# Kernel optimization log

Measured on AMD Instinct MI355X. Metric: run time of the kernel, lower is better.

The kernel has to match this reference:

```python
"""Hybrid chunk-causal streaming-encoder block (Hymba-style parallel head groups).

One trunk layer (DEPTH = 1), over all SEQ positions at once:
  mod  = SiLU(c) @ W_ada + b_ada -> adaLN (shift, scale, gate) for the mixer and the FFN sub-layer
  h    = RMSNorm(x) * (1 + scale) + shift
  P    = h @ W_in  (single combined input projection; columns partitioned as
         [conv B | conv C | conv h | MLA q-latent | MLA kv-latent | MLA rotary key])
  conv group : B * causal_depthwise_conv3(C * h_conv)           (D_MODEL/2 channels, 8 groups)
  MLA group  : multi-head latent attention, low-rank q and kv, decoupled rotary key,
               block-causal chunk mask (CHUNK = 64), swept in 128-query blocks
  x    = x + gate * W_out(concat(groupRMS(conv), groupRMS(MLA)))
  h2   = RMSNorm(x) * (1 + scale2) + shift2
  x    = x + gate2 * PEER(h2)   (product-key retrieval over 128^2 single-neuron experts)
  y    = RMSNorm(x)

Inputs: x (BATCH, SEQ, D_MODEL) f32, c (BATCH, D_MODEL) f32, per-layer weights with leading DEPTH axis.
Output: (BATCH, SEQ, D_MODEL).
"""
import jax, jax.numpy as jnp
from jax import lax
import numpy as np

D_MODEL = 2048
BATCH = 4
SEQ = 2048
DEPTH = 1

CHUNK = 64
Q_BLOCK = 128
D_CONV = D_MODEL // 2
CONV_GROUPS = 8
CONV_K = 3
QK_NOPE = 128
QK_ROPE = 64
V_HEAD = 128
MLA_HEADS = (D_MODEL // 2) // V_HEAD
D_ATTN_OUT = MLA_HEADS * V_HEAD
Q_LORA = D_MODEL // 4
KV_LORA = D_MODEL // 4
ROPE_THETA = 10000.0
D_MIX = D_CONV + D_ATTN_OUT
IN_SPLIT_SIZES = (D_CONV, D_CONV, D_CONV, Q_LORA, KV_LORA, QK_ROPE)
IN_COLS = sum(IN_SPLIT_SIZES)
PEER_HEADS = 8
PEER_N_KEYS = 128
PEER_N_EXPERTS = PEER_N_KEYS * PEER_N_KEYS
PEER_QDIM = 256
PEER_TOPK = 16
PEER_TOKEN_BLOCK = 128
N_MOD = 6
EPS = 1e-6
NEG_INF = -1e30


def rms_norm(x, g):
    x32 = x.astype(jnp.float32)
    y = x32 * lax.rsqrt(jnp.mean(x32 * x32, axis=-1, keepdims=True) + EPS)
    return (y * g.astype(jnp.float32)).astype(x.dtype)


def group_rms_norm(x, g, n_groups):
    shp = x.shape
    xg = x.reshape(shp[:-1] + (n_groups, shp[-1] // n_groups)).astype(jnp.float32)
    y = xg * lax.rsqrt(jnp.mean(xg * xg, axis=-1, keepdims=True) + EPS)
    return (y.reshape(shp) * g.astype(jnp.float32)).astype(x.dtype)


def rope_tables(seq, dim):
    inv = 1.0 / (ROPE_THETA ** (jnp.arange(0, dim, 2, dtype=jnp.float32) / dim))
    ang = jnp.arange(seq, dtype=jnp.float32)[:, None] * inv[None, :]
    return jnp.cos(ang), jnp.sin(ang)


def apply_rope(x, cos, sin):
    x32 = x.astype(jnp.float32)
    x1, x2 = jnp.split(x32, 2, axis=-1)
    out = jnp.concatenate([x1 * cos - x2 * sin, x2 * cos + x1 * sin], axis=-1)
    return out.astype(x.dtype)


def short_conv_mixer(b_gate, c_gate, h, conv_w):
    z = c_gate * h
    seq = z.shape[1]
    zp = jnp.pad(z, ((0, 0), (CONV_K - 1, 0), (0, 0)))
    y = conv_w[0] * zp[:, 0:seq]
    for k in range(1, CONV_K):
        y = y + conv_w[k] * zp[:, k:k + seq]
    return b_gate * y


def mla_attention(q_lat, kv_lat, k_rope_raw, g_q_lat, w_uq, g_kv_lat, w_ukv):
    bsz, seq, _ = q_lat.shape
    q = (rms_norm(q_lat, g_q_lat) @ w_uq).reshape(bsz, seq, MLA_HEADS, QK_NOPE + QK_ROPE)
    q_nope, q_rope = q[..., :QK_NOPE], q[..., QK_NOPE:]
    kv = (rms_norm(kv_lat, g_kv_lat) @ w_ukv).reshape(bsz, seq, MLA_HEADS, QK_NOPE + V_HEAD)
    k_nope, v = kv[..., :QK_NOPE], kv[..., QK_NOPE:]
    cos, sin = rope_tables(seq, QK_ROPE)
    q_rope = apply_rope(q_rope, cos[None, :, None, :], sin[None, :, None, :])
    k_rope = apply_rope(k_rope_raw, cos[None], sin[None])
    scale = (QK_NOPE + QK_ROPE) ** -0.5
    chunk_id = jnp.arange(seq) // CHUNK
    outs = []
    for blk in range(seq // Q_BLOCK):
        q0, q1 = blk * Q_BLOCK, (blk + 1) * Q_BLOCK
        s = (jnp.einsum('bqhd,bkhd->bhqk', q_nope[:, q0:q1], k_nope[:, :q1])
             + jnp.einsum('bqhr,bkr->bhqk', q_rope[:, q0:q1], k_rope[:, :q1])).astype(jnp.float32) * scale
        mask = chunk_id[None, :q1] <= chunk_id[q0:q1, None]
        s = jnp.where(mask, s, NEG_INF)
        p = jax.nn.softmax(s, axis=-1).astype(v.dtype)
        outs.append(jnp.einsum('bhqk,bkhd->bqhd', p, v[:, :q1]))
    o = jnp.concatenate(outs, axis=1)
    return o.reshape(bsz, seq, D_ATTN_OUT)


def peer_ffn(h, w_q, sub_keys, u_tab, v_tab):
    bsz, seq, d = h.shape
    q = (h @ w_q).reshape(bsz, seq, PEER_HEADS, 2, PEER_QDIM // 2)
    scores = jnp.einsum('bshpd,hpnd->bshpn', q, sub_keys).astype(jnp.float32)
    top_v, top_i = lax.top_k(scores, PEER_TOPK)
    cand = top_v[..., 0, :, None] + top_v[..., 1, None, :]
    cand = cand.reshape(bsz, seq, PEER_HEADS, PEER_TOPK * PEER_TOPK)
    best_v, best_i = lax.top_k(cand, PEER_TOPK)
    i1 = jnp.take_along_axis(top_i[..., 0, :], best_i // PEER_TOPK, axis=-1)
    i2 = jnp.take_along_axis(top_i[..., 1, :], best_i % PEER_TOPK, axis=-1)
    expert = i1 * PEER_N_KEYS + i2
    gate = jax.nn.softmax(best_v, axis=-1).astype(h.dtype)
    n_sel = PEER_HEADS * PEER_TOPK
    n_blk = (bsz * seq) // PEER_TOKEN_BLOCK
    hb = h.reshape(n_blk, PEER_TOKEN_BLOCK, d)
    eb = expert.reshape(n_blk, PEER_TOKEN_BLOCK, n_sel)
    gb = gate.reshape(n_blk, PEER_TOKEN_BLOCK, n_sel)

    def token_block(args):
        hx, ids, g = args
        u = u_tab[ids]
        a = jnp.einsum('td,tnd->tn', hx, u)
        act = jax.nn.gelu(a, approximate=False) * g
        return jnp.einsum('tn,tnd->td', act, v_tab[ids])

    out = lax.map(token_block, (hb, eb, gb))
    return out.reshape(bsz, seq, d)


def setup_inputs(seed: int = 0) -> dict:
    key = jax.random.key(seed)
    ks = jax.random.split(key, 20)
    f32 = jnp.float32
    nrm = lambda k, shape, s: jax.random.normal(k, shape, f32) * s
    gain = lambda k, shape: 1.0 + 0.02 * jax.random.normal(k, shape, f32)
    L = DEPTH
    return {
        'x': jax.random.normal(ks[0], (BATCH, SEQ, D_MODEL), f32),
        'c': jax.random.normal(ks[1], (BATCH, D_MODEL), f32),
        'w_ada': nrm(ks[2], (L, D_MODEL, N_MOD * D_MODEL), 0.5 * D_MODEL ** -0.5),
        'b_ada': nrm(ks[3], (L, N_MOD * D_MODEL), 0.02),
        'g_norm_mix': gain(ks[4], (L, D_MODEL)),
        'w_in': nrm(ks[5], (L, D_MODEL, IN_COLS), D_MODEL ** -0.5),
        'conv_w': nrm(ks[6], (L, CONV_K, D_CONV), CONV_K ** -0.5),
        'g_q_lat': gain(ks[7], (L, Q_LORA)),
        'w_uq': nrm(ks[8], (L, Q_LORA, MLA_HEADS * (QK_NOPE + QK_ROPE)), Q_LORA ** -0.5),
        'g_kv_lat': gain(ks[9], (L, KV_LORA)),
        'w_ukv': nrm(ks[10], (L, KV_LORA, MLA_HEADS * (QK_NOPE + V_HEAD)), KV_LORA ** -0.5),
        'g_out_conv': gain(ks[11], (L, D_CONV)),
        'g_out_attn': gain(ks[12], (L, D_ATTN_OUT)),
        'w_out': nrm(ks[13], (L, D_MIX, D_MODEL), D_MIX ** -0.5),
        'g_norm_ffn': gain(ks[14], (L, D_MODEL)),
        'peer_w_q': nrm(ks[15], (L, D_MODEL, PEER_HEADS * PEER_QDIM), D_MODEL ** -0.5),
        'peer_sub_keys': nrm(ks[16], (L, PEER_HEADS, 2, PEER_N_KEYS, PEER_QDIM // 2), (PEER_QDIM // 2) ** -0.5),
        'peer_u': nrm(ks[17], (L, PEER_N_EXPERTS, D_MODEL), D_MODEL ** -0.5),
        'peer_v': nrm(ks[18], (L, PEER_N_EXPERTS, D_MODEL), PEER_HEADS ** -0.5),
        'g_final': gain(ks[19], (D_MODEL,)),
    }


def reference(x, c, w_ada, b_ada, g_norm_mix, w_in, conv_w, g_q_lat, w_uq, g_kv_lat, w_ukv,
              g_out_conv, g_out_attn, w_out, g_norm_ffn, peer_w_q, peer_sub_keys, peer_u, peer_v, g_final):
    split_at = np.cumsum(IN_SPLIT_SIZES)[:-1].tolist()
    c_act = jax.nn.silu(c)
    for l in range(DEPTH):
        mod = c_act @ w_ada[l] + b_ada[l]
        sh_m, sc_m, gt_m, sh_f, sc_f, gt_f = [m[:, None, :] for m in jnp.split(mod, N_MOD, axis=-1)]
        h = rms_norm(x, g_norm_mix[l]) * (1 + sc_m) + sh_m
        proj = h @ w_in[l]
        b_g, c_g, h_c, q_lat, kv_lat, k_rope_raw = jnp.split(proj, split_at, axis=-1)
        conv_out = short_conv_mixer(b_g, c_g, h_c, conv_w[l])
        attn_out = mla_attention(q_lat, kv_lat, k_rope_raw, g_q_lat[l], w_uq[l],
                                 g_kv_lat[l], w_ukv[l])
        merged = jnp.concatenate([group_rms_norm(conv_out, g_out_conv[l], CONV_GROUPS),
                                  group_rms_norm(attn_out, g_out_attn[l], MLA_HEADS)], axis=-1)
        x = x + gt_m * (merged @ w_out[l])
        h2 = rms_norm(x, g_norm_ffn[l]) * (1 + sc_f) + sh_f
        x = x + gt_f * peer_ffn(h2, peer_w_q[l], peer_sub_keys[l], peer_u[l], peer_v[l])
    return rms_norm(x, g_final)
```

## Files before the change

### kernel.hip

```cpp
#include <hip/hip_runtime.h>
#include <cstdio>
#include <cstdint>

#ifndef N_LAUNCH_PER_PHASE
#define N_LAUNCH_PER_PHASE 0
#endif

#define DI __device__ __forceinline__
typedef unsigned short u16;
typedef __attribute__((ext_vector_type(8))) short bf16x8;
typedef __attribute__((ext_vector_type(16))) float f32x16;
typedef __attribute__((ext_vector_type(2))) __bf16 bf2_t;
typedef __attribute__((ext_vector_type(2))) float f2_t;
typedef __attribute__((ext_vector_type(4))) unsigned u32x4;
typedef __attribute__((ext_vector_type(2))) unsigned u32x2;
#define MFMA(a, b, c) __builtin_amdgcn_mfma_f32_32x32x16_bf16((a), (b), (c), 0, 0, 0)

constexpr int T_ = 8192, D_ = 2048, S_ = 2048;
constexpr int INC = 4160;
constexpr float EPS = 1e-6f;
constexpr int NPH = 13;

constexpr size_t al256(size_t x) { return (x + 255) & ~(size_t)255; }
constexpr size_t WS_BAR = 0;
constexpr size_t WS_MOD = 32768;
constexpr size_t WS_ROPE = WS_MOD + al256(4 * 12288 * 4);
constexpr size_t WS_WINT = WS_ROPE + al256(2048 * 32 * 8);
constexpr size_t WS_WUQT = WS_WINT + al256((size_t)4224 * 2048 * 2);
constexpr size_t WS_WUKVT = WS_WUQT + al256((size_t)1536 * 512 * 2);
constexpr size_t WS_WOUTT = WS_WUKVT + al256((size_t)2048 * 512 * 2);
constexpr size_t WS_WQT = WS_WOUTT + al256((size_t)2048 * 2048 * 2);
constexpr size_t WS_SK = WS_WQT + al256((size_t)2048 * 2048 * 2);
constexpr size_t WS_U = WS_SK + al256((size_t)262144 * 2);
constexpr size_t WS_V = WS_U + al256((size_t)16384 * 2048);
constexpr size_t WS_H = WS_V + al256((size_t)16384 * 2048);
constexpr size_t WS_P = WS_H + al256((size_t)T_ * D_ * 2);
constexpr size_t WS_Q = WS_P + al256((size_t)T_ * INC * 2);
constexpr size_t WS_K = WS_Q + al256((size_t)T_ * 1536 * 2);
constexpr size_t WS_VT = WS_K + al256((size_t)T_ * 1536 * 2);
constexpr size_t WS_MG = WS_VT + al256((size_t)T_ * 1024 * 2);
constexpr size_t WS_X1 = WS_MG + al256((size_t)T_ * D_ * 2);
constexpr size_t WS_IDS = WS_X1 + al256((size_t)T_ * D_ * 4);
constexpr size_t WS_GATE = WS_IDS + al256((size_t)T_ * 128 * 4);
constexpr size_t WS_USC = WS_GATE + al256((size_t)T_ * 128 * 4);
constexpr size_t WS_VSC = WS_USC + 65536;
constexpr size_t WS_MODP = WS_VSC + 65536;
constexpr size_t WS_ACT = WS_MODP + al256((size_t)4 * 4 * 12288 * 4);
constexpr size_t WS_END = WS_ACT + al256((size_t)T_ * 128 * 4);
constexpr size_t WS_PA = WS_MG;
constexpr size_t WS_OUTP = WS_Q;
static_assert(WS_VT + (size_t)T_ * 1024 * 2 - WS_Q >= (size_t)T_ * D_ * 4, "OUTP alias");
static_assert((size_t)8 * T_ * 128 * 4 <= (size_t)T_ * D_ * 2, "PA alias");

constexpr int LDS_BYTES = 16 + 2 * 2 * 128 * 72 * 2 + 512;

struct Params {
  const float* in[20];
  float* out;
  char* ws;
  int ph_lo, ph_hi, coop, pad;
};

DI unsigned pk2(float a, float b) { f2_t v = {a, b}; bf2_t r = __builtin_convertvector(v, bf2_t); return __builtin_bit_cast(unsigned, r); }
DI float bflo(unsigned u) { return __uint_as_float(u << 16); }
DI float bfhi(unsigned u) { return __uint_as_float(u & 0xffff0000u); }
DI float dot2(unsigned a, unsigned b, float c) { return __builtin_amdgcn_fdot2_f32_bf16(__builtin_bit_cast(bf2_t, a), __builtin_bit_cast(bf2_t, b), c, false); }
DI float wave_sum(float v) {
#pragma unroll
  for (int o = 32; o >= 1; o >>= 1) v += __shfl_xor(v, o);
  return v;
}

#define XB_TMO      128
#define XB_XCNT(j)  (256  + 64 * (j))
#define XB_XSUB(j)  (1280 + 64 * (j))
#define XB_XGEN(j)  (2304 + 64 * (j))
#define XB_TOP      3328
#define XB_TOPGEN   3392
#define XCD_BAR_WORDS 3456
#define XB_SPIN_CAP (1u << 22)
#define LAS __attribute__((address_space(3)))
DI unsigned xb_ld(unsigned* p) { return __hip_atomic_load(p, __ATOMIC_RELAXED, __HIP_MEMORY_SCOPE_AGENT); }
DI unsigned xb_add(unsigned* p, unsigned v) { return __hip_atomic_fetch_add(p, v, __ATOMIC_RELAXED, __HIP_MEMORY_SCOPE_AGENT); }
DI unsigned xb_xcc_id() { return (unsigned)__builtin_amdgcn_s_getreg((3 << 11) | 20) & 0xFu; }
#define XB_SPIN(cond, bar) do { unsigned _sp = 0; while (cond) { __builtin_amdgcn_s_sleep(1); \
    if ((++_sp & 255u) == 0u) { if (xb_ld(&(bar)[XB_TMO])) break; if (_sp > XB_SPIN_CAP) { atomicAdd(&(bar)[XB_TMO], 1u); break; } } } } while (0)
struct XcdBarrier { unsigned* bar; unsigned x; volatile LAS unsigned* st; };
DI XcdBarrier xcd_barrier_post(unsigned* bar, volatile LAS unsigned* st) {
  XcdBarrier b; b.bar = bar; b.x = xb_xcc_id(); b.st = st;
  if (threadIdx.x == 0) (void)xb_add(&bar[XB_XCNT(b.x)], 1u);
  return b;
}
DI void xcd_barrier_complete(unsigned* bar, unsigned x, unsigned& nloc, unsigned& nx) {
  const unsigned G = gridDim.x * gridDim.y * gridDim.z;
  unsigned sum, cnt, mine, sp = 0u;
  for (;;) {
    sum = 0u; cnt = 0u; mine = 0u;
#pragma unroll
    for (unsigned j = 0; j < 16; ++j) { const unsigned c = xb_ld(&bar[XB_XCNT(j)]); sum += c; cnt += (c > 0u) ? 1u : 0u; mine = (j == x) ? c : mine; }
    if (sum == G) break;
    __builtin_amdgcn_s_sleep(1);
    if ((++sp & 255u) == 0u) { if (xb_ld(&bar[XB_TMO])) break; if (sp > XB_SPIN_CAP) { atomicAdd(&bar[XB_TMO], 1u); break; } }
  }
  nloc = mine > 0u ? mine : 1u; nx = cnt > 0u ? cnt : 1u;
}
DI void xcd_barrier(const XcdBarrier& b) {
  asm volatile("s_waitcnt vmcnt(0)" ::: "memory");
  __syncthreads();
  if (threadIdx.x == 0) {
    unsigned* bar = b.bar;
    __builtin_amdgcn_s_waitcnt(0);
    unsigned nloc = b.st[0], nx = b.st[1];
    if (nloc == 0u) { xcd_barrier_complete(bar, b.x, nloc, nx); b.st[0] = nloc; b.st[1] = nx; }
    const unsigned old = xb_add(&bar[XB_XSUB(b.x)], 1u);
    const unsigned gen = old / nloc;
    if (old + 1u == (gen + 1u) * nloc) {
      __builtin_amdgcn_fence(__ATOMIC_RELEASE, "agent");
      asm volatile("s_waitcnt vmcnt(0)" ::: "memory");
      const unsigned og = xb_add(&bar[XB_TOP], 1u);
      const unsigned tg = og / nx;
      if (og + 1u == (tg + 1u) * nx) xb_add(&bar[XB_TOPGEN], 1u);
      else XB_SPIN(xb_ld(&bar[XB_TOPGEN]) == tg, bar);
      __builtin_amdgcn_fence(__ATOMIC_ACQUIRE, "agent");
      xb_add(&bar[XB_XGEN(b.x)], 1u);
      asm volatile("s_waitcnt vmcnt(0)" ::: "memory");
    } else {
      XB_SPIN(xb_ld(&bar[XB_XGEN(b.x)]) == gen, bar);
      __builtin_amdgcn_fence(__ATOMIC_ACQUIRE, "agent");
      asm volatile("s_waitcnt vmcnt(0)" ::: "memory");
    }
  }
// ... 61 lines not shown
DI void tile_rstd512(const u16* __restrict__ A, int lda, int m0, float* rs) {
  const int tid = threadIdx.x, row = tid >> 1, half = tid & 1;
  const uint4* p = (const uint4*)(A + (size_t)(m0 + row) * lda + half * 256);
  float ss = 0.f;
#pragma unroll 8
  for (int i = 0; i < 32; ++i) {
    uint4 v = p[i];
    ss = dot2(v.x, v.x, ss); ss = dot2(v.y, v.y, ss); ss = dot2(v.z, v.z, ss); ss = dot2(v.w, v.w, ss);
  }
  ss += __shfl_xor(ss, 1);
  if (half == 0) rs[row] = rsqrtf(ss * (1.f / 512.f) + EPS);
}

DI void transpose_item(const float* __restrict__ src, int N, int K, const float* __restrict__ scale, u16* __restrict__ dst, int tk, int tn, char* smem) {
  float* tile = (float*)(smem + 16);
  const int t = threadIdx.x;
  __syncthreads();
  {
    const int rr = t >> 4, c4 = (t & 15) * 4;
#pragma unroll
    for (int ps = 0; ps < 4; ++ps) {
      const int kk = ps * 16 + rr, k = tk * 64 + kk;
      float4 v = *(const float4*)(src + (size_t)k * N + tn * 64 + c4);
      const float sc = scale ? scale[k] : 1.f;
      tile[kk * 65 + c4 + 0] = v.x * sc; tile[kk * 65 + c4 + 1] = v.y * sc; tile[kk * 65 + c4 + 2] = v.z * sc; tile[kk * 65 + c4 + 3] = v.w * sc;
    }
  }
  __syncthreads();
  {
    const int n = t & 63, kc = (t >> 6) * 16;
    unsigned o[8];
#pragma unroll
    for (int j = 0; j < 8; ++j) o[j] = pk2(tile[(kc + 2 * j) * 65 + n], tile[(kc + 2 * j + 1) * 65 + n]);
    uint4* d = (uint4*)(dst + (size_t)(tn * 64 + n) * K + tk * 64 + kc);
    d[0] = make_uint4(o[0], o[1], o[2], o[3]); d[1] = make_uint4(o[4], o[5], o[6], o[7]);
  }
}

DI void convert_item(const float* __restrict__ src, u16* __restrict__ dst, size_t base) {
  const int t = threadIdx.x;
#pragma unroll
  for (int st = 0; st < 4; ++st) {
    const size_t idx = base + st * 2048 + t * 8;
    float4 a = *(const float4*)(src + idx), b = *(const float4*)(src + idx + 4);
    *(uint4*)(dst + idx) = make_uint4(pk2(a.x, a.y), pk2(a.z, a.w), pk2(b.x, b.y), pk2(b.z, b.w));
  }
}

DI float wave_max(float v) {
#pragma unroll
  for (int o = 32; o >= 1; o >>= 1) v = fmaxf(v, __shfl_xor(v, o));
  return v;
}
DI void fp8_rows_item(const float* __restrict__ src, unsigned char* __restrict__ dst, float* __restrict__ scales, int item) {
  const int lane = threadIdx.x & 63, w = threadIdx.x >> 6;
  const int row = item * 4 + w;
  const float* sr = src + (size_t)row * 2048 + lane * 16;
  float4 v[8];
  float amax = 0.f;
#pragma unroll
  for (int j = 0; j < 2; ++j)
#pragma unroll
    for (int q = 0; q < 4; ++q) {
      const float4 t = *(const float4*)(sr + 1024 * j + q * 4);
      v[j * 4 + q] = t;
      amax = fmaxf(amax, fmaxf(fmaxf(fabsf(t.x), fabsf(t.y)), fmaxf(fabsf(t.z), fabsf(t.w))));
    }
  amax = wave_max(amax);
  int e = 0;
  if (amax > 0.f) e = (int)floorf(log2f(384.f / amax));
  e = e < -100 ? -100 : (e > 100 ? 100 : e);
  const float sc = ldexpf(1.f, e);
  if (lane == 0) scales[row] = ldexpf(1.f, -e);
#pragma unroll
  for (int j = 0; j < 2; ++j) {
    unsigned d[4];
#pragma unroll
    for (int q = 0; q < 4; ++q) {
      const float4 t = v[j * 4 + q];
      unsigned pk = __builtin_amdgcn_cvt_pk_fp8_f32(t.x * sc, t.y * sc, 0, false);
      pk = __builtin_amdgcn_cvt_pk_fp8_f32(t.z * sc, t.w * sc, pk, true);
      d[q] = pk;
    }
    *(uint4*)(dst + (size_t)row * 2048 + 1024 * j + lane * 16) = make_uint4(d[0], d[1], d[2], d[3]);
  }
}

DI void mod_item(const Params& p, int item, char* smem) {
  float* cact = (float*)(smem + 16);
  float* red = cact + 4 * 512;
  const int t = threadIdx.x;
  const int cgi = item % 192, ksp = item / 192, kbase = ksp * 512;
  const float* c = p.in[1]; const float* W = p.in[2];
  float* mod = (float*)(p.ws + WS_MODP);
  __syncthreads();
  for (int i = t; i < 4 * 512; i += 256) { float v = c[(i >> 9) * 2048 + kbase + (i & 511)]; cact[i] = v / (1.f + __expf(-v)); }
  __syncthreads();
  const int cq = t & 15, kl = t >> 4, c0 = cgi * 64;
  float acc[4][4];
#pragma unroll
  for (int b = 0; b < 4; ++b)
#pragma unroll
    for (int j = 0; j < 4; ++j) acc[b][j] = 0.f;
  const float* wp = W + (size_t)(kbase + kl) * 12288 + c0 + cq * 4;
#pragma unroll 8
  for (int i = 0; i < 32; ++i) {
    const int k = kl + 16 * i;
    float4 w4 = *(const float4*)(wp + (size_t)i * 16 * 12288);
#pragma unroll
    for (int b = 0; b < 4; ++b) {
      const float a = cact[b * 512 + k];
      acc[b][0] += a * w4.x; acc[b][1] += a * w4.y; acc[b][2] += a * w4.z; acc[b][3] += a * w4.w;
    }
  }
#pragma unroll
  for (int b = 0; b < 4; ++b)
#pragma unroll
    for (int j = 0; j < 4; ++j) red[(kl * 16 + cq) * 17 + b * 4 + j] = acc[b][j];
  __syncthreads();
  {
    const int b = t >> 6, col = t & 63, q = col >> 2, j = col & 3;
    float s = 0.f;
#pragma unroll
    for (int k2 = 0; k2 < 16; ++k2) s += red[(k2 * 16 + q) * 17 + b * 4 + j];
    mod[(size_t)ksp * 49152 + b * 12288 + c0 + col] = s;
  }
}

constexpr int P0_MOD = 768;
constexpr int P0_TIN = 32 * 65, P0_TUQ = 8 * 24, P0_TUKV = 8 * 32, P0_TOUT = 32 * 32, P0_TWQ = 32 * 32;
constexpr int P0_SK = 32, P0_UV = 0, P0_ROPE = 32;
DI void phase0(const Params& p, char* smem) {
  constexpr int o1 = P0_MOD, o2 = o1 + P0_TIN, o3 = o2 + P0_TUQ, o4 = o3 + P0_TUKV, o5 = o4 + P0_TOUT, o6 = o5 + P0_TWQ, o7 = o6 + P0_SK, o8 = o7 + P0_UV, o9 = o8 + P0_UV, o10 = o9 + P0_ROPE;
  for (int it = blockIdx.x; it < o10; it += gridDim.x) {
    if (it < o1) mod_item(p, it, smem);
    else if (it < o2) { int j = it - o1; transpose_item(p.in[5], INC, 2048, nullptr, (u16*)(p.ws + WS_WINT), j / 65, j % 65, smem); }
    else if (it < o3) { int j = it - o2; transpose_item(p.in[8], 1536, 512, p.in[7], (u16*)(p.ws + WS_WUQT), j / 24, j % 24, smem); }
    else if (it < o4) { int j = it - o3; transpose_item(p.in[10], 2048, 512, p.in[9], (u16*)(p.ws + WS_WUKVT), j / 32, j % 32, smem); }
    else if (it < o5) { int j = it - o4; int tk = j / 32; transpose_item(p.in[13], 2048, 2048, tk < 16 ? p.in[11] : p.in[12] - 1024, (u16*)(p.ws + WS_WOUTT), tk, j % 32, smem); }
    else if (it < o6) { int j = it - o5; transpose_item(p.in[15], 2048, 2048, nullptr, (u16*)(p.ws + WS_WQT), j / 32, j % 32, smem); }
    else if (it < o7) convert_item(p.in[16], (u16*)(p.ws + WS_SK), (size_t)(it - o6) * 8192);
    else if (it < o8) fp8_rows_item(p.in[17], (unsigned char*)(p.ws + WS_U), (float*)(p.ws + WS_USC), it - o7);
    else if (it < o9) fp8_rows_item(p.in[18], (unsigned char*)(p.ws + WS_V), (float*)(p.ws + WS_VSC), it - o8);
    else {
      float2* rope = (float2*)(p.ws + WS_ROPE);
      const int base = (it - o9) * 2048;
      for (int e = threadIdx.x; e < 2048; e += 256) {
        const int idx = base + e, pos = idx >> 5, j = idx & 31;
        const float inv = 1.0f / powf(10000.0f, (float)(2 * j) / 64.0f);
        const float ang = (float)pos * inv;
        rope[idx] = make_float2(cosf(ang), sinf(ang));
      }
    }
  }
}

DI void norm_rows(const float* __restrict__ X, const float* __restrict__ g, const float* mod, int bstride, u16* __restrict__ out) {
  const int lane = threadIdx.x & 63, w = threadIdx.x >> 6;
  for (int row = blockIdx.x * 4 + w; row < T_; row += gridDim.x * 4) {
    const float* xr = X + (size_t)row * D_;
    float4 v[8];
    float ss = 0.f;
#pragma unroll
    for (int j = 0; j < 8; ++j) { v[j] = *(const float4*)(xr + j * 256 + lane * 4); ss += v[j].x * v[j].x + v[j].y * v[j].y + v[j].z * v[j].z + v[j].w * v[j].w; }
    ss = wave_sum(ss);
    const float rstd = rsqrtf(ss * (1.f / D_) + EPS);
    const int b = row >> 11;
    const float* sh = mod + b * bstride;
    const float* sc = sh + 2048;
#pragma unroll
    for (int j = 0; j < 8; ++j) {
      const int d = j * 256 + lane * 4;
      const float4 gg = *(const float4*)(g + d), s4 = *(const float4*)(sc + d), h4 = *(const float4*)(sh + d);
      const float o0 = v[j].x * rstd * gg.x * (1.f + s4.x) + h4.x;
      const float o1 = v[j].y * rstd * gg.y * (1.f + s4.y) + h4.y;
      const float o2 = v[j].z * rstd * gg.z * (1.f + s4.z) + h4.z;
      const float o3 = v[j].w * rstd * gg.w * (1.f + s4.w) + h4.w;
      *(uint2*)(out + (size_t)row * D_ + d) = make_uint2(pk2(o0, o1), pk2(o2, o3));
    }
  }
}
DI void phase1(const Params& p, char* smem) {
  const float* mp = (const float*)(p.ws + WS_MODP); float* mod = (float*)(p.ws + WS_MOD); const float* bias = p.in[3];
  for (int i = blockIdx.x * 256 + threadIdx.x; i < 49152; i += gridDim.x * 256)
    mod[i] = ((mp[i] + mp[49152 + i]) + mp[2 * 49152 + i]) + mp[3 * 49152 + i] + bias[i % 12288];
  float* lm = (float*)(smem + 16);
  __syncthreads();
  for (int i = threadIdx.x; i < 4 * 4096; i += 256) {
    const int b = i >> 12, c = i & 4095, src = b * 12288 + c;
    lm[i] = ((mp[src] + mp[49152 + src]) + mp[2 * 49152 + src]) + mp[3 * 49152 + src] + bias[c];
  }
  __syncthreads();
  norm_rows(p.in[0], p.in[4], lm, 4096, (u16*)(p.ws + WS_H));
}

constexpr int CTR_TILE = 3520, CTR_CHUNK = 3584;
DI int grab(unsigned* ctr, char* smem) {
  __syncthreads();
  if (threadIdx.x == 0) *(volatile unsigned*)(smem + 8) = atomicAdd(ctr, 1u);
  __syncthreads();
  return (int)*(volatile unsigned*)(smem + 8);
}
DI void uv_chunk(const Params& p, int c) {
#pragma unroll 1
  for (int i = 0; i < 4; ++i) {
    const int item = c * 4 + i;
    if (item < 4096) fp8_rows_item(p.in[17], (unsigned char*)(p.ws + WS_U), (float*)(p.ws + WS_USC), item);
    else fp8_rows_item(p.in[18], (unsigned char*)(p.ws + WS_V), (float*)(p.ws + WS_VSC), item - 4096);
  }
}
DI void phase2(const Params& p, char* smem) {
  const u16* H = (const u16*)(p.ws + WS_H); const u16* W = (const u16*)(p.ws + WS_WINT); u16* P = (u16*)(p.ws + WS_P);
  unsigned* ctr = (unsigned*)(p.ws + WS_BAR);
  if (blockIdx.x & 1) {
#pragma unroll 1
    for (int q = 0; q < 4; ++q) { const int c = grab(ctr + CTR_CHUNK, smem); if (c < 2048) uv_chunk(p, c); }
  }
  for (;;) {
    const int it = grab(ctr + CTR_TILE, smem);
    if (it >= 64 * 33) break;
    const int tn = it / 64, tm = it % 64;
    gemm_tile<true>(H, D_, W, D_, D_, tm * 128, tn * 128, smem, [&](f32x16 (&acc)[2][2], int mb, int nb, int r, int hi) __attribute__((always_inline)) {
      if (nb >= INC) return;
#pragma unroll
      for (int mi = 0; mi < 2; ++mi)
#pragma unroll
        for (int ni = 0; ni < 2; ++ni)
#pragma unroll
          for (int g = 0; g < 4; ++g) {
            const int row = mb + mi * 32 + r, col = nb + ni * 32 + hi * 4 + 8 * g;
            *(uint2*)(P + (size_t)row * INC + col) = make_uint2(pk2(acc[mi][ni][4 * g], acc[mi][ni][4 * g + 1]), pk2(acc[mi][ni][4 * g + 2], acc[mi][ni][4 * g + 3]));
          }
    });
  }
  for (;;) {
    const int c = grab(ctr + CTR_CHUNK, smem);
    if (c >= 2048) break;
    uv_chunk(p, c);
  }
}

DI void phase3(const Params& p, char* smem) {
  const u16* P = (const u16*)(p.ws + WS_P);
  u16* Q = (u16*)(p.ws + WS_Q); u16* Kb = (u16*)(p.ws + WS_K); u16* VT = (u16*)(p.ws + WS_VT); u16* MG = (u16*)(p.ws + WS_MG);
  const float2* rope = (const float2*)(p.ws + WS_ROPE);
  float* rs = (float*)(smem + 16 + 2 * 2 * 128 * 72 * 2);
  constexpr int NQ = 64 * 12, NKV = 64 * 16, NKR = 1024, NCV = 1024;
  const float qscale = 0.07216878364870322f * 1.4426950408889634f;
  for (int it = blockIdx.x; it < NQ + NKV + NKR + NCV; it += gridDim.x) {
    if (it < NQ) {
      const int tn = it / 64, tm = it % 64;
      __syncthreads();
      tile_rstd512(P + 3072, INC, tm * 128, rs);
      gemm_tile<true>(P + 3072, INC, (const u16*)(p.ws + WS_WUQT), 512, 512, tm * 128, tn * 128, smem, [&](f32x16 (&acc)[2][2], int mb, int nb, int r, int hi) __attribute__((always_inline)) {
        const bool is_rope = ((nb >> 6) % 3) == 2;
#pragma unroll
        for (int mi = 0; mi < 2; ++mi) {
          const int row = mb + mi * 32 + r;
          const float sc = rs[row - tm * 128] * qscale;
          const int pos = row & (S_ - 1);
#pragma unroll
          for (int g = 0; g < 4; ++g) {
            const int j = hi * 4 + 8 * g;
            float a0[4], a1[4];
#pragma unroll
            for (int e = 0; e < 4; ++e) { a0[e] = acc[mi][0][4 * g + e] * sc; a1[e] = acc[mi][1][4 * g + e] * sc; }
            if (is_rope) {
#pragma unroll
              for (int e = 0; e < 4; ++e) {
                const float2 cs = rope[pos * 32 + j + e];
                const float x1 = a0[e], x2 = a1[e];
                a0[e] = x1 * cs.x - x2 * cs.y; a1[e] = x2 * cs.x + x1 * cs.y;
              }
            }
            *(uint2*)(Q + (size_t)row * 1536 + nb + j) = make_uint2(pk2(a0[0], a0[1]), pk2(a0[2], a0[3]));
            *(uint2*)(Q + (size_t)row * 1536 + nb + 32 + j) = make_uint2(pk2(a1[0], a1[1]), pk2(a1[2], a1[3]));
          }
        }
      });
    } else if (it < NQ + NKV) {
      const int j2 = it - NQ, tn = j2 / 64, tm = j2 % 64;
      __syncthreads();
      tile_rstd512(P + 3584, INC, tm * 128, rs);
      const int head = tn >> 1;
      if ((tn & 1) == 0) {
        gemm_tile<true>(P + 3584, INC, (const u16*)(p.ws + WS_WUKVT), 512, 512, tm * 128, tn * 128, smem, [&](f32x16 (&acc)[2][2], int mb, int nb, int r, int hi) __attribute__((always_inline)) {
#pragma unroll
          for (int mi = 0; mi < 2; ++mi) {
            const int row = mb + mi * 32 + r;
            const float sc = rs[row - tm * 128];
// ... 235 lines not shown
      const u16* bp = SK + ((size_t)(h * 2 + pp) * 128 + r) * 128 + hi * 8;
#pragma unroll
      for (int ks = 0; ks < 8; ++ks) {
        const bf16x8 af = *(const bf16x8*)(ap + ks * 16);
#pragma unroll
        for (int nt = 0; nt < 4; ++nt) { const bf16x8 bf = *(const bf16x8*)(bp + nt * 32 * 128 + ks * 16); acc[nt] = MFMA(af, bf, acc[nt]); }
      }
#pragma unroll
      for (int nt = 0; nt < 4; ++nt)
#pragma unroll
        for (int i = 0; i < 16; ++i) sc[(pp * 64 + rh * 32 + hi * 4 + (i & 3) + 8 * (i >> 2)) * 129 + nt * 32 + r] = acc[nt][i];
    }
    __syncthreads();
    if (tid < 128) {
      float* row = sc + tid * 129;
      unsigned keys[16];
#pragma unroll
      for (int j = 0; j < 16; ++j) keys[j] = 0u;
#pragma unroll 4
      for (int n = 0; n < 128; ++n) {
        unsigned x = (f2ord(row[n]) & 0xFFFFFF80u) | (unsigned)(127 - n);
        TOPK_INSERT(keys, x);
      }
      float vals[16];
#pragma unroll
      for (int j = 0; j < 16; ++j) vals[j] = row[127 - (keys[j] & 127u)];
#pragma unroll
      for (int j = 0; j < 16; ++j) { row[j] = vals[j]; row[16 + j] = __int_as_float((int)(127 - (keys[j] & 127u))); }
    }
    __syncthreads();
    if (tid < 64) {
      const float* ra = sc + tid * 129; const float* rb = sc + (64 + tid) * 129;
      float a[16], bq[16];
#pragma unroll
      for (int j = 0; j < 16; ++j) { a[j] = ra[j]; bq[j] = rb[j]; }
      unsigned keys[16];
#pragma unroll
      for (int j = 0; j < 16; ++j) keys[j] = 0u;
#pragma unroll
      for (int i = 0; i < 16; ++i)
#pragma unroll
        for (int j = 0; j < 16; ++j)
          if ((i + 1) * (j + 1) <= 16) {
            unsigned x = (f2ord(a[i] + bq[j]) & 0xFFFFFF00u) | (unsigned)(255 - (i * 16 + j));
            TOPK_INSERT(keys, x);
          }
      float bv[16]; int ex[16];
      float mx = -1e30f;
#pragma unroll
      for (int q = 0; q < 16; ++q) {
        const int flat = 255 - (int)(keys[q] & 255u), i = flat >> 4, j = flat & 15;
        bv[q] = ra[i] + rb[j];
        ex[q] = __float_as_int(ra[16 + i]) * 128 + __float_as_int(rb[16 + j]);
        mx = fmaxf(mx, bv[q]);
      }
      float sum = 0.f;
#pragma unroll
      for (int q = 0; q < 16; ++q) { bv[q] = __expf(bv[q] - mx); sum += bv[q]; }
      const float inv = 1.f / sum;
      const size_t o = (size_t)(tile * 64 + tid) * 128 + h * 16;
#pragma unroll
      for (int q = 0; q < 16; q += 4) {
        *(int4*)(IDS + o + q) = make_int4(ex[q], ex[q + 1], ex[q + 2], ex[q + 3]);
        *(float4*)(GATE + o + q) = make_float4(bv[q] * inv, bv[q + 1] * inv, bv[q + 2] * inv, bv[q + 3] * inv);
      }
    }
  }
}

constexpr int CTR_UQ = 4096, CTR_VQ = 4608;
DI f2_t cvt8lo(unsigned w) { return __builtin_amdgcn_cvt_pk_f32_fp8(w, false); }
DI f2_t cvt8hi(unsigned w) { return __builtin_amdgcn_cvt_pk_f32_fp8(w, true); }
template <class F>
DI void xcd_queue(unsigned* ctrs, int nchunks, char* smem, F&& f) {
  const int x0 = (int)(xb_xcc_id() & 7u);
#pragma unroll 1
  for (int k = 0; k < 8; ++k) {
    const int s = (x0 + k) & 7;
    for (;;) { const int c = grab(ctrs + 64 * s, smem); if (c >= nchunks) break; f(s, c); }
  }
}
DI void wave_lds_sync() { asm volatile("s_waitcnt lgkmcnt(0)" ::: "memory"); __builtin_amdgcn_wave_barrier(); }

DI void phase9(const Params& p, char* smem) {
  const u16* H2 = (const u16*)(p.ws + WS_H); const unsigned char* U8 = (const unsigned char*)(p.ws + WS_U);
  const int* IDS = (const int*)(p.ws + WS_IDS); float* PA = (float*)(p.ws + WS_PA);
  const int lane = threadIdx.x & 63, w = threadIdx.x >> 6, g = lane >> 4, l15 = lane & 15;
  const int b3 = (lane >> 3) & 1, b2 = (lane >> 2) & 1, b1 = (lane >> 1) & 1, b0 = lane & 1;
  int* lw = (int*)(smem + 16) + w * 256;
  xcd_queue((unsigned*)(p.ws + WS_BAR) + CTR_UQ, 512, smem, [&](int s, int c) __attribute__((always_inline)) {
#pragma unroll 1
    for (int t = 0; t < 4; ++t) {
      const int tok = __builtin_amdgcn_readfirstlane(c * 16 + w * 4 + t);
      const int i0 = IDS[(size_t)tok * 128 + lane], i1 = IDS[(size_t)tok * 128 + 64 + lane];
      const u16* hptr = H2 + (size_t)tok * D_ + s * 256 + l15 * 16;
      const uint4 h0 = *(const uint4*)hptr, h1 = *(const uint4*)(hptr + 8);
      wave_lds_sync();
      lw[(lane & 3) * 32 + (lane >> 2)] = i0;
      lw[(lane & 3) * 32 + 16 + (lane >> 2)] = i1;
      wave_lds_sync();
      f2_t hp[8];
      hp[0] = f2_t{bflo(h0.x), bfhi(h0.x)}; hp[1] = f2_t{bflo(h0.y), bfhi(h0.y)}; hp[2] = f2_t{bflo(h0.z), bfhi(h0.z)}; hp[3] = f2_t{bflo(h0.w), bfhi(h0.w)};
      hp[4] = f2_t{bflo(h1.x), bfhi(h1.x)}; hp[5] = f2_t{bflo(h1.y), bfhi(h1.y)}; hp[6] = f2_t{bflo(h1.z), bfhi(h1.z)}; hp[7] = f2_t{bflo(h1.w), bfhi(h1.w)};
      const unsigned char* ub = U8 + s * 256 + l15 * 16;
#pragma unroll
      for (int batch = 0; batch < 2; ++batch) {
        int ida[16];
#pragma unroll
        for (int q = 0; q < 4; ++q) { const int4 v = *(const int4*)(lw + g * 32 + batch * 16 + q * 4); ida[q * 4] = v.x; ida[q * 4 + 1] = v.y; ida[q * 4 + 2] = v.z; ida[q * 4 + 3] = v.w; }
        u32x4 rows[16];
#pragma unroll
        for (int k = 0; k < 16; ++k) rows[k] = *(const u32x4*)(ub + (size_t)ida[k] * 2048);
        float part[16];
#pragma unroll
        for (int k = 0; k < 16; ++k) {
          f2_t acc = {0.f, 0.f};
#pragma unroll
          for (int d = 0; d < 4; ++d) { const unsigned ww = rows[k][d]; acc += cvt8lo(ww) * hp[2 * d]; acc += cvt8hi(ww) * hp[2 * d + 1]; }
          part[k] = acc.x + acc.y;
        }
        float q8[8], q4[4], q2[2];
#pragma unroll
        for (int k = 0; k < 8; ++k) q8[k] = (b3 ? part[8 + k] : part[k]) + __shfl_xor(b3 ? part[k] : part[8 + k], 8);
#pragma unroll
        for (int k = 0; k < 4; ++k) q4[k] = (b2 ? q8[4 + k] : q8[k]) + __shfl_xor(b2 ? q8[k] : q8[4 + k], 4);
#pragma unroll
        for (int k = 0; k < 2; ++k) q2[k] = (b1 ? q4[2 + k] : q4[k]) + __shfl_xor(b1 ? q4[k] : q4[2 + k], 2);
        const float rr = (b0 ? q2[1] : q2[0]) + __shfl_xor(b0 ? q2[0] : q2[1], 1);
        PA[((size_t)s * T_ + tok) * 128 + 4 * (batch * 16 + l15) + g] = rr;
      }
    }
  });
}

DI void phase10(const Params& p) {
  const float* PA = (const float*)(p.ws + WS_PA); float* ACT = (float*)(p.ws + WS_ACT);
  const int* IDS = (const int*)(p.ws + WS_IDS); const float* GATE = (const float*)(p.ws + WS_GATE);
  const float* USC = (const float*)(p.ws + WS_USC); const float* VSC = (const float*)(p.ws + WS_VSC);
  for (int i = blockIdx.x * 256 + threadIdx.x; i < T_ * 128; i += gridDim.x * 256) {
    float a = 0.f;
#pragma unroll
    for (int s = 0; s < 8; ++s) a += PA[(size_t)s * T_ * 128 + i];
    const int id = IDS[i];
    a *= USC[id];
    ACT[i] = 0.5f * a * (1.f + erff(a * 0.70710678118654752f)) * GATE[i] * VSC[id];
  }
}

DI void phase11(const Params& p, char* smem) {
  const unsigned char* V8 = (const unsigned char*)(p.ws + WS_V);
  const int* IDS = (const int*)(p.ws + WS_IDS); const float* ACT = (const float*)(p.ws + WS_ACT); float* OUTP = (float*)(p.ws + WS_OUTP);
  const int lane = threadIdx.x & 63, w = threadIdx.x >> 6, g = lane >> 4, l15 = lane & 15;
  const int b5 = (lane >> 5) & 1, b4 = (lane >> 4) & 1;
  int* lw = (int*)(smem + 16) + w * 256;
  float* lf = (float*)(lw + 128);
  xcd_queue((unsigned*)(p.ws + WS_BAR) + CTR_VQ, 512, smem, [&](int s, int c) __attribute__((always_inline)) {
#pragma unroll 1
    for (int t = 0; t < 4; ++t) {
      const int tok = __builtin_amdgcn_readfirstlane(c * 16 + w * 4 + t);
      const int i0 = IDS[(size_t)tok * 128 + lane], i1 = IDS[(size_t)tok * 128 + 64 + lane];
      const float a0 = ACT[(size_t)tok * 128 + lane], a1 = ACT[(size_t)tok * 128 + 64 + lane];
      wave_lds_sync();
      lw[(lane & 3) * 32 + (lane >> 2)] = i0; lw[(lane & 3) * 32 + 16 + (lane >> 2)] = i1;
      lf[(lane & 3) * 32 + (lane >> 2)] = a0; lf[(lane & 3) * 32 + 16 + (lane >> 2)] = a1;
      wave_lds_sync();
      f2_t o[8];
#pragma unroll
      for (int i = 0; i < 8; ++i) o[i] = f2_t{0.f, 0.f};
      const unsigned char* vb = V8 + s * 256 + l15 * 16;
#pragma unroll
      for (int batch = 0; batch < 2; ++batch) {
        int ida[16]; float aa[16];
#pragma unroll
        for (int q = 0; q < 4; ++q) {
          const int4 v = *(const int4*)(lw + g * 32 + batch * 16 + q * 4); ida[q * 4] = v.x; ida[q * 4 + 1] = v.y; ida[q * 4 + 2] = v.z; ida[q * 4 + 3] = v.w;
          const float4 f = *(const float4*)(lf + g * 32 + batch * 16 + q * 4); aa[q * 4] = f.x; aa[q * 4 + 1] = f.y; aa[q * 4 + 2] = f.z; aa[q * 4 + 3] = f.w;
        }
        u32x4 rows[16];
#pragma unroll
        for (int k = 0; k < 16; ++k) rows[k] = *(const u32x4*)(vb + (size_t)ida[k] * 2048);
#pragma unroll
        for (int k = 0; k < 16; ++k) {
          const f2_t a2 = {aa[k], aa[k]};
#pragma unroll
          for (int d = 0; d < 4; ++d) { const unsigned ww = rows[k][d]; o[2 * d] += a2 * cvt8lo(ww); o[2 * d + 1] += a2 * cvt8hi(ww); }
        }
      }
      float ov[16];
#pragma unroll
      for (int d = 0; d < 4; ++d) { ov[4 * d] = o[2 * d].x; ov[4 * d + 1] = o[2 * d].y; ov[4 * d + 2] = o[2 * d + 1].x; ov[4 * d + 3] = o[2 * d + 1].y; }
      float q8[8], q4[4];
#pragma unroll
      for (int k = 0; k < 8; ++k) q8[k] = (b5 ? ov[8 + k] : ov[k]) + __shfl_xor(b5 ? ov[k] : ov[8 + k], 32);
#pragma unroll
      for (int k = 0; k < 4; ++k) q4[k] = (b4 ? q8[4 + k] : q8[k]) + __shfl_xor(b4 ? q8[k] : q8[4 + k], 16);
      *(float4*)(OUTP + (size_t)tok * D_ + s * 256 + l15 * 16 + 8 * b5 + 4 * b4) = make_float4(q4[0], q4[1], q4[2], q4[3]);
    }
  });
}

DI void phase12(const Params& p) {
  const float* X1 = (const float*)(p.ws + WS_X1); const float* OUTP = (const float*)(p.ws + WS_OUTP);
  const float* mod = (const float*)(p.ws + WS_MOD); const float* gfin = p.in[19];
  const int lane = threadIdx.x & 63, w = threadIdx.x >> 6;
  for (int row = blockIdx.x * 4 + w; row < T_; row += gridDim.x * 4) {
    const float* gt = mod + (row >> 11) * 12288 + 5 * 2048;
    float4 v[8];
    float ss = 0.f;
#pragma unroll
    for (int j = 0; j < 8; ++j) {
      const int d = j * 256 + lane * 4;
      const float4 xv = *(const float4*)(X1 + (size_t)row * D_ + d), ov = *(const float4*)(OUTP + (size_t)row * D_ + d), gv = *(const float4*)(gt + d);
      v[j] = make_float4(xv.x + gv.x * ov.x, xv.y + gv.y * ov.y, xv.z + gv.z * ov.z, xv.w + gv.w * ov.w);
      ss += v[j].x * v[j].x + v[j].y * v[j].y + v[j].z * v[j].z + v[j].w * v[j].w;
    }
    ss = wave_sum(ss);
    const float rstd = rsqrtf(ss * (1.f / D_) + EPS);
#pragma unroll
    for (int j = 0; j < 8; ++j) {
      const int d = j * 256 + lane * 4;
      const float4 gv = *(const float4*)(gfin + d);
      *(float4*)(p.out + (size_t)row * D_ + d) = make_float4(v[j].x * rstd * gv.x, v[j].y * rstd * gv.y, v[j].z * rstd * gv.z, v[j].w * rstd * gv.w);
    }
  }
}

__global__ void __launch_bounds__(256, 2) mega(Params p) {
  extern __shared__ __attribute__((aligned(16))) char smem[];
  XcdBarrier xb;
  const bool multi = (p.ph_hi - p.ph_lo) > 1;
  if (multi) {
    if (threadIdx.x == 0) *(uint4*)smem = make_uint4(0u, 0u, 0u, 0u);
    __syncthreads();
    xb = xcd_barrier_post((unsigned*)(p.ws + WS_BAR), (volatile LAS unsigned*)smem);
  }
#ifndef PHMASK
#define PHMASK 0x1fff
#endif
#ifndef REPMASK
#define REPMASK 0
#endif
#define RUN_PHASE(n, call) if (p.ph_lo <= (n) && (n) < p.ph_hi) { \
    if ((n) > p.ph_lo) { xcd_barrier(xb); } \
    if (PHMASK & (1 << (n))) { call; if (REPMASK & (1 << (n))) { __syncthreads(); call; } } }
  RUN_PHASE(0, phase0(p, smem))
  RUN_PHASE(1, phase1(p, smem))
#ifdef BARX
  for (int i = 0; i < BARX; ++i) xcd_barrier(xb);
#endif
  RUN_PHASE(2, phase2(p, smem))
  RUN_PHASE(3, phase3(p, smem))
  RUN_PHASE(4, phase4(p, smem))
  RUN_PHASE(5, phase5(p, smem))
  RUN_PHASE(6, norm_rows((const float*)(p.ws + WS_X1), p.in[14], (const float*)(p.ws + WS_MOD) + 3 * 2048, 12288, (u16*)(p.ws + WS_H)))
  RUN_PHASE(7, phase7(p, smem))
  RUN_PHASE(8, phase8(p, smem))
  RUN_PHASE(9, phase9(p, smem))
  RUN_PHASE(10, phase10(p))
  RUN_PHASE(11, phase11(p, smem))
  RUN_PHASE(12, phase12(p))
}

extern "C" void kernel_launch(void* const* d_in, const int* in_sizes, int n_in, void* d_out, int out_size, void* d_ws, size_t ws_size, hipStream_t stream) {
  static int grid = 0;
  if (grid == 0) {
    if (n_in != 20 || ws_size < WS_END) { fprintf(stderr, "kernel_launch: unexpected n_in %d / ws_size %zu (need %zu)\n", n_in, ws_size, (size_t)WS_END); grid = -1; return; }
    int dev = 0, cus = 0, per_cu = 0;
    hipGetDevice(&dev);
    hipDeviceGetAttribute(&cus, hipDeviceAttributeMultiprocessorCount, dev);
    hipFuncSetAttribute((const void*)mega, hipFuncAttributeMaxDynamicSharedMemorySize, LDS_BYTES);
    hipOccupancyMaxActiveBlocksPerMultiprocessor(&per_cu, (const void*)mega, 256, LDS_BYTES);
    if (per_cu < 1) { fprintf(stderr, "kernel_launch: occupancy query says %d\n", per_cu); per_cu = 1; }
    if (per_cu > 2) per_cu = 2;
    grid = cus * per_cu;
    fprintf(stderr, "kernel_launch: grid %d (%d per CU)\n", grid, per_cu);
  }
  if (grid < 0) return;
  Params p{};
  for (int i = 0; i < 20; ++i) p.in[i] = (const float*)d_in[i];
  p.out = (float*)d_out; p.ws = (char*)d_ws;
#if N_LAUNCH_PER_PHASE
  p.coop = 0;
  for (int ph = 0; ph < NPH; ++ph) {
    p.ph_lo = ph; p.ph_hi = ph + 1;
    hipLaunchKernelGGL(mega, dim3(grid), dim3(256), LDS_BYTES, stream, p);
  }
#else
  hipMemsetAsync((char*)d_ws + WS_BAR, 0, WS_MOD, stream);
  p.coop = 0; p.ph_lo = 0; p.ph_hi = NPH;
  void* args[] = {&p};
  hipError_t e = hipLaunchCooperativeKernel((const void*)mega, dim3(grid), dim3(256), args, LDS_BYTES, stream);
  if (e != hipSuccess) fprintf(stderr, "cooperative launch failed: %s (grid %d)\n", hipGetErrorString(e), grid);
#endif
}
```

Baseline: 1.308 ms.

## Quantize PEER up-projection to int8 with sdot4 and store FFN output as bf16

```diff
diff --git a/kernel.hip b/kernel.hip
--- a/kernel.hip
+++ b/kernel.hip
@@ -46,7 +46,9 @@
 constexpr size_t WS_VSC = WS_USC + 65536;
 constexpr size_t WS_MODP = WS_VSC + 65536;
 constexpr size_t WS_ACT = WS_MODP + al256((size_t)4 * 4 * 12288 * 4);
-constexpr size_t WS_END = WS_ACT + al256((size_t)T_ * 128 * 4);
+constexpr size_t WS_H2Q = WS_ACT + al256((size_t)T_ * 128 * 4);
+constexpr size_t WS_HSC = WS_H2Q + al256((size_t)T_ * D_);
+constexpr size_t WS_END = WS_HSC + al256((size_t)T_ * 4);
 constexpr size_t WS_PA = WS_MG;
 constexpr size_t WS_OUTP = WS_Q;
 static_assert(WS_VT + (size_t)T_ * 1024 * 2 - WS_Q >= (size_t)T_ * D_ * 4, "OUTP alias");
@@ -274,6 +276,36 @@
       pk = __builtin_amdgcn_cvt_pk_fp8_f32(t.z * sc, t.w * sc, pk, true);
       d[q] = pk;
     }
+    *(uint4*)(dst + (size_t)row * 2048 + 1024 * j + lane * 16) = make_uint4(d[0], d[1], d[2], d[3]);
+  }
+}
+
+DI unsigned pack_i8x4(float a, float b, float c, float d) {
+  const int ia = __float2int_rn(a), ib = __float2int_rn(b), ic = __float2int_rn(c), id = __float2int_rn(d);
+  return (unsigned)(ia & 0xff) | ((unsigned)(ib & 0xff) << 8) | ((unsigned)(ic & 0xff) << 16) | ((unsigned)id << 24);
+}
+DI void i8_rows_item(const float* __restrict__ src, unsigned char* __restrict__ dst, float* __restrict__ scales, int item) {
+  const int lane = threadIdx.x & 63, w = threadIdx.x >> 6;
+  const int row = item * 4 + w;
+  const float* sr = src + (size_t)row * 2048 + lane * 16;
+  float4 v[8];
+  float amax = 0.f;
+#pragma unroll
+  for (int j = 0; j < 2; ++j)
+#pragma unroll
+    for (int q = 0; q < 4; ++q) {
+      const float4 t = *(const float4*)(sr + 1024 * j + q * 4);
+      v[j * 4 + q] = t;
+      amax = fmaxf(amax, fmaxf(fmaxf(fabsf(t.x), fabsf(t.y)), fmaxf(fabsf(t.z), fabsf(t.w))));
+    }
+  amax = wave_max(amax);
+  const float sc = amax > 0.f ? 127.f / amax : 0.f;
+  if (lane == 0) scales[row] = amax * (1.f / 127.f);
+#pragma unroll
+  for (int j = 0; j < 2; ++j) {
+    unsigned d[4];
+#pragma unroll
+    for (int q = 0; q < 4; ++q) { const float4 t = v[j * 4 + q]; d[q] = pack_i8x4(t.x * sc, t.y * sc, t.z * sc, t.w * sc); }
     *(uint4*)(dst + (size_t)row * 2048 + 1024 * j + lane * 16) = make_uint4(d[0], d[1], d[2], d[3]);
   }
 }
@@ -347,7 +379,8 @@
   }
 }
 
-DI void norm_rows(const float* __restrict__ X, const float* __restrict__ g, const float* mod, int bstride, u16* __restrict__ out) {
+template <bool Q8>
+DI void norm_rows(const float* __restrict__ X, const float* __restrict__ g, const float* mod, int bstride, u16* __restrict__ out, unsigned char* __restrict__ outq, float* __restrict__ qscale) {
   const int lane = threadIdx.x & 63, w = threadIdx.x >> 6;
   for (int row = blockIdx.x * 4 + w; row < T_; row += gridDim.x * 4) {
     const float* xr = X + (size_t)row * D_;
@@ -360,6 +393,7 @@
     const int b = row >> 11;
     const float* sh = mod + b * bstride;
     const float* sc = sh + 2048;
+    float amax = 0.f;
 #pragma unroll
     for (int j = 0; j < 8; ++j) {
       const int d = j * 256 + lane * 4;
@@ -369,6 +403,14 @@
       const float o2 = v[j].z * rstd * gg.z * (1.f + s4.z) + h4.z;
       const float o3 = v[j].w * rstd * gg.w * (1.f + s4.w) + h4.w;
       *(uint2*)(out + (size_t)row * D_ + d) = make_uint2(pk2(o0, o1), pk2(o2, o3));
+      if (Q8) { v[j] = make_float4(o0, o1, o2, o3); amax = fmaxf(amax, fmaxf(fmaxf(fabsf(o0), fabsf(o1)), fmaxf(fabsf(o2), fabsf(o3)))); }
+    }
+    if (Q8) {
+      amax = wave_max(amax);
+      const float qs = amax > 0.f ? 127.f / amax : 0.f;
+      if (lane == 0) qscale[row] = amax * (1.f / 127.f);
+#pragma unroll
+      for (int j = 0; j < 8; ++j) *(unsigned*)(outq + (size_t)row * D_ + j * 256 + lane * 4) = pack_i8x4(v[j].x * qs, v[j].y * qs, v[j].z * qs, v[j].w * qs);
     }
   }
 }
@@ -383,7 +425,7 @@
     lm[i] = ((mp[src] + mp[49152 + src]) + mp[2 * 49152 + src]) + mp[3 * 49152 + src] + bias[c];
   }
   __syncthreads();
-  norm_rows(p.in[0], p.in[4], lm, 4096, (u16*)(p.ws + WS_H));
+  norm_rows<false>(p.in[0], p.in[4], lm, 4096, (u16*)(p.ws + WS_H), nullptr, nullptr);
 }
 
 constexpr int CTR_TILE = 3520, CTR_CHUNK = 3584;
@@ -397,7 +439,7 @@
 #pragma unroll 1
   for (int i = 0; i < 4; ++i) {
     const int item = c * 4 + i;
-    if (item < 4096) fp8_rows_item(p.in[17], (unsigned char*)(p.ws + WS_U), (float*)(p.ws + WS_USC), item);
+    if (item < 4096) i8_rows_item(p.in[17], (unsigned char*)(p.ws + WS_U), (float*)(p.ws + WS_USC), item);
     else fp8_rows_item(p.in[18], (unsigned char*)(p.ws + WS_V), (float*)(p.ws + WS_VSC), item - 4096);
   }
 }
@@ -799,26 +841,22 @@
 }
 DI void wave_lds_sync() { asm volatile("s_waitcnt lgkmcnt(0)" ::: "memory"); __builtin_amdgcn_wave_barrier(); }
 
-DI void phase9(const Params& p, char* smem) {
-  const u16* H2 = (const u16*)(p.ws + WS_H); const unsigned char* U8 = (const unsigned char*)(p.ws + WS_U);
-  const int* IDS = (const int*)(p.ws + WS_IDS); float* PA = (float*)(p.ws + WS_PA);
+DI void phase9(const Params& p, char* smem, int rep) {
+  const unsigned char* H2Q = (const unsigned char*)(p.ws + WS_H2Q); const unsigned char* U8 = (const unsigned char*)(p.ws + WS_U);
+  const int* IDS = (const int*)(p.ws + WS_IDS); int* PA = (int*)(p.ws + WS_PA);
   const int lane = threadIdx.x & 63, w = threadIdx.x >> 6, g = lane >> 4, l15 = lane & 15;
   const int b3 = (lane >> 3) & 1, b2 = (lane >> 2) & 1, b1 = (lane >> 1) & 1, b0 = lane & 1;
   int* lw = (int*)(smem + 16) + w * 256;
-  xcd_queue((unsigned*)(p.ws + WS_BAR) + CTR_UQ, 512, smem, [&](int s, int c) __attribute__((always_inline)) {
+  xcd_queue((unsigned*)(p.ws + WS_BAR) + CTR_UQ + rep * 8, 512, smem, [&](int s, int c) __attribute__((always_inline)) {
 #pragma unroll 1
     for (int t = 0; t < 4; ++t) {
       const int tok = __builtin_amdgcn_readfirstlane(c * 16 + w * 4 + t);
       const int i0 = IDS[(size_t)tok * 128 + lane], i1 = IDS[(size_t)tok * 128 + 64 + lane];
-      const u16* hptr = H2 + (size_t)tok * D_ + s * 256 + l15 * 16;
-      const uint4 h0 = *(const uint4*)hptr, h1 = *(const uint4*)(hptr + 8);
+      const u32x4 hq = *(const u32x4*)(H2Q + (size_t)tok * D_ + s * 256 + l15 * 16);
       wave_lds_sync();
       lw[(lane & 3) * 32 + (lane >> 2)] = i0;
       lw[(lane & 3) * 32 + 16 + (lane >> 2)] = i1;
       wave_lds_sync();
-      f2_t hp[8];
-      hp[0] = f2_t{bflo(h0.x), bfhi(h0.x)}; hp[1] = f2_t{bflo(h0.y), bfhi(h0.y)}; hp[2] = f2_t{bflo(h0.z), bfhi(h0.z)}; hp[3] = f2_t{bflo(h0.w), bfhi(h0.w)};
-      hp[4] = f2_t{bflo(h1.x), bfhi(h1.x)}; hp[5] = f2_t{bflo(h1.y), bfhi(h1.y)}; hp[6] = f2_t{bflo(h1.z), bfhi(h1.z)}; hp[7] = f2_t{bflo(h1.w), bfhi(h1.w)};
       const unsigned char* ub = U8 + s * 256 + l15 * 16;
 #pragma unroll
       for (int batch = 0; batch < 2; ++batch) {
@@ -828,22 +866,22 @@
         u32x4 rows[16];
 #pragma unroll
         for (int k = 0; k < 16; ++k) rows[k] = *(const u32x4*)(ub + (size_t)ida[k] * 2048);
-        float part[16];
+        int part[16];
 #pragma unroll
         for (int k = 0; k < 16; ++k) {
-          f2_t acc = {0.f, 0.f};
-#pragma unroll
-          for (int d = 0; d < 4; ++d) { const unsigned ww = rows[k][d]; acc += cvt8lo(ww) * hp[2 * d]; acc += cvt8hi(ww) * hp[2 * d + 1]; }
-          part[k] = acc.x + acc.y;
+          int acc = 0;
+#pragma unroll
+          for (int d = 0; d < 4; ++d) acc = __builtin_amdgcn_sdot4((int)rows[k][d], (int)hq[d], acc, false);
+          part[k] = acc;
         }
-        float q8[8], q4[4], q2[2];
+        int q8[8], q4[4], q2[2];
 #pragma unroll
         for (int k = 0; k < 8; ++k) q8[k] = (b3 ? part[8 + k] : part[k]) + __shfl_xor(b3 ? part[k] : part[8 + k], 8);
 #pragma unroll
         for (int k = 0; k < 4; ++k) q4[k] = (b2 ? q8[4 + k] : q8[k]) + __shfl_xor(b2 ? q8[k] : q8[4 + k], 4);
 #pragma unroll
         for (int k = 0; k < 2; ++k) q2[k] = (b1 ? q4[2 + k] : q4[k]) + __shfl_xor(b1 ? q4[k] : q4[2 + k], 2);
-        const float rr = (b0 ? q2[1] : q2[0]) + __shfl_xor(b0 ? q2[0] : q2[1], 1);
+        const int rr = (b0 ? q2[1] : q2[0]) + __shfl_xor(b0 ? q2[0] : q2[1], 1);
         PA[((size_t)s * T_ + tok) * 128 + 4 * (batch * 16 + l15) + g] = rr;
       }
     }
@@ -851,27 +889,27 @@
 }
 
 DI void phase10(const Params& p) {
-  const float* PA = (const float*)(p.ws + WS_PA); float* ACT = (float*)(p.ws + WS_ACT);
+  const int* PA = (const int*)(p.ws + WS_PA); float* ACT = (float*)(p.ws + WS_ACT); const float* HSC = (const float*)(p.ws + WS_HSC);
   const int* IDS = (const int*)(p.ws + WS_IDS); const float* GATE = (const float*)(p.ws + WS_GATE);
   const float* USC = (const float*)(p.ws + WS_USC); const float* VSC = (const float*)(p.ws + WS_VSC);
   for (int i = blockIdx.x * 256 + threadIdx.x; i < T_ * 128; i += gridDim.x * 256) {
-    float a = 0.f;
-#pragma unroll
-    for (int s = 0; s < 8; ++s) a += PA[(size_t)s * T_ * 128 + i];
+    int ai = 0;
+#pragma unroll
+    for (int s = 0; s < 8; ++s) ai += PA[(size_t)s * T_ * 128 + i];
     const int id = IDS[i];
-    a *= USC[id];
+    const float a = (float)ai * USC[id] * HSC[i >> 7];
     ACT[i] = 0.5f * a * (1.f + erff(a * 0.70710678118654752f)) * GATE[i] * VSC[id];
   }
 }
 
-DI void phase11(const Params& p, char* smem) {
+DI void phase11(const Params& p, char* smem, int rep) {
   const unsigned char* V8 = (const unsigned char*)(p.ws + WS_V);
-  const int* IDS = (const int*)(p.ws + WS_IDS); const float* ACT = (const float*)(p.ws + WS_ACT); float* OUTP = (float*)(p.ws + WS_OUTP);
+  const int* IDS = (const int*)(p.ws + WS_IDS); const float* ACT = (const float*)(p.ws + WS_ACT); u16* OUTP = (u16*)(p.ws + WS_OUTP);
   const int lane = threadIdx.x & 63, w = threadIdx.x >> 6, g = lane >> 4, l15 = lane & 15;
   const int b5 = (lane >> 5) & 1, b4 = (lane >> 4) & 1;
   int* lw = (int*)(smem + 16) + w * 256;
   float* lf = (float*)(lw + 128);
-  xcd_queue((unsigned*)(p.ws + WS_BAR) + CTR_VQ, 512, smem, [&](int s, int c) __attribute__((always_inline)) {
+  xcd_queue((unsigned*)(p.ws + WS_BAR) + CTR_VQ + rep * 8, 512, smem, [&](int s, int c) __attribute__((always_inline)) {
 #pragma unroll 1
     for (int t = 0; t < 4; ++t) {
       const int tok = __builtin_amdgcn_readfirstlane(c * 16 + w * 4 + t);
@@ -911,13 +949,13 @@
       for (int k = 0; k < 8; ++k) q8[k] = (b5 ? ov[8 + k] : ov[k]) + __shfl_xor(b5 ? ov[k] : ov[8 + k], 32);
 #pragma unroll
       for (int k = 0; k < 4; ++k) q4[k] = (b4 ? q8[4 + k] : q8[k]) + __shfl_xor(b4 ? q8[k] : q8[4 + k], 16);
-      *(float4*)(OUTP + (size_t)tok * D_ + s * 256 + l15 * 16 + 8 * b5 + 4 * b4) = make_float4(q4[0], q4[1], q4[2], q4[3]);
+      *(uint2*)(OUTP + (size_t)tok * D_ + s * 256 + l15 * 16 + 8 * b5 + 4 * b4) = make_uint2(pk2(q4[0], q4[1]), pk2(q4[2], q4[3]));
     }
   });
 }
 
 DI void phase12(const Params& p) {
-  const float* X1 = (const float*)(p.ws + WS_X1); const float* OUTP = (const float*)(p.ws + WS_OUTP);
+  const float* X1 = (const float*)(p.ws + WS_X1); const u16* OUTP = (const u16*)(p.ws + WS_OUTP);
   const float* mod = (const float*)(p.ws + WS_MOD); const float* gfin = p.in[19];
   const int lane = threadIdx.x & 63, w = threadIdx.x >> 6;
   for (int row = blockIdx.x * 4 + w; row < T_; row += gridDim.x * 4) {
@@ -927,7 +965,9 @@
 #pragma unroll
     for (int j = 0; j < 8; ++j) {
       const int d = j * 256 + lane * 4;
-      const float4 xv = *(const float4*)(X1 + (size_t)row * D_ + d), ov = *(const float4*)(OUTP + (size_t)row * D_ + d), gv = *(const float4*)(gt + d);
+      const float4 xv = *(const float4*)(X1 + (size_t)row * D_ + d), gv = *(const float4*)(gt + d);
+      const uint2 ob = *(const uint2*)(OUTP + (size_t)row * D_ + d);
+      const float4 ov = make_float4(bflo(ob.x), bfhi(ob.x), bflo(ob.y), bfhi(ob.y));
       v[j] = make_float4(xv.x + gv.x * ov.x, xv.y + gv.y * ov.y, xv.z + gv.z * ov.z, xv.w + gv.w * ov.w);
       ss += v[j].x * v[j].x + v[j].y * v[j].y + v[j].z * v[j].z + v[j].w * v[j].w;
     }
@@ -957,9 +997,10 @@
 #ifndef REPMASK
 #define REPMASK 0
 #endif
+  int rep = 0;
 #define RUN_PHASE(n, call) if (p.ph_lo <= (n) && (n) < p.ph_hi) { \
     if ((n) > p.ph_lo) { xcd_barrier(xb); } \
-    if (PHMASK & (1 << (n))) { call; if (REPMASK & (1 << (n))) { __syncthreads(); call; } } }
+    if (PHMASK & (1 << (n))) { call; if (REPMASK & (1 << (n))) { xcd_barrier(xb); rep = 1; call; rep = 0; } } }
   RUN_PHASE(0, phase0(p, smem))
   RUN_PHASE(1, phase1(p, smem))
 #ifdef BARX
@@ -969,12 +1010,12 @@
   RUN_PHASE(3, phase3(p, smem))
   RUN_PHASE(4, phase4(p, smem))
   RUN_PHASE(5, phase5(p, smem))
-  RUN_PHASE(6, norm_rows((const float*)(p.ws + WS_X1), p.in[14], (const float*)(p.ws + WS_MOD) + 3 * 2048, 12288, (u16*)(p.ws + WS_H)))
+  RUN_PHASE(6, norm_rows<true>((const float*)(p.ws + WS_X1), p.in[14], (const float*)(p.ws + WS_MOD) + 3 * 2048, 12288, (u16*)(p.ws + WS_H), (unsigned char*)(p.ws + WS_H2Q), (float*)(p.ws + WS_HSC)))
   RUN_PHASE(7, phase7(p, smem))
   RUN_PHASE(8, phase8(p, smem))
-  RUN_PHASE(9, phase9(p, smem))
+  RUN_PHASE(9, phase9(p, smem, rep))
   RUN_PHASE(10, phase10(p))
-  RUN_PHASE(11, phase11(p, smem))
+  RUN_PHASE(11, phase11(p, smem, rep))
   RUN_PHASE(12, phase12(p))
 }
 
```

Result: faster. 1.271 ms (-2.8%).
